# Performance work log

Measured on AMD Instinct MI355X. Metric: run time of the kernel, lower is better.

Reference implementation:

```python
import math
import jax, jax.numpy as jnp
from jax import lax

D_MODEL = 2048
BATCH = 16
SEQ = 2048
DEPTH = 2

CHUNK = 64
EPS = 1e-6
NEG_INF = -1e30
ROPE_THETA = 500000.0

N_HEADS_A = 8
HEAD_DIM = 128
ROT_DIM = HEAD_DIM // 4
N_IDX_HEADS = 8
IDX_DIM = 64
IDX_ROT_DIM = IDX_DIM // 4
TOPK_MAX = 256
Q_BLOCK = 128
WIDTH_A = N_HEADS_A * HEAD_DIM

WIDTH_B = D_MODEL // 4
SSM_GROUP = 16
N_SSM_GROUPS = WIDTH_B // SSM_GROUP
SSM_STATE = 64

WIDTH_C = D_MODEL // 4
POOL_WINDOWS = (2, 4, 8, 16)
POOL_GROUP = WIDTH_C // 4

N_BRANCH = 3

D_FF = 5504
CONV_WIDTH = 3

Q_W = WIDTH_A
K_W = HEAD_DIM
V_W = HEAD_DIM
QI_W = N_IDX_HEADS * IDX_DIM
KI_W = IDX_DIM
WI_W = N_IDX_HEADS
U_W = WIDTH_B
P_W = WIDTH_C
IN_SPLITS = (Q_W, Q_W + K_W, Q_W + K_W + V_W, Q_W + K_W + V_W + QI_W,
             Q_W + K_W + V_W + QI_W + KI_W, Q_W + K_W + V_W + QI_W + KI_W + WI_W,
             Q_W + K_W + V_W + QI_W + KI_W + WI_W + U_W)
D_IN = Q_W + K_W + V_W + QI_W + KI_W + WI_W + U_W + P_W


def rms_norm(x, g):
    xf = x.astype(jnp.float32)
    y = xf * lax.rsqrt(jnp.mean(xf * xf, axis=-1, keepdims=True) + EPS)
    return (y * g.astype(jnp.float32)).astype(x.dtype)


def partial_rope(x, pos, rot_dim):
    half = rot_dim // 2
    inv_freq = ROPE_THETA ** (-jnp.arange(half, dtype=jnp.float32) * (2.0 / rot_dim))
    ang = pos.astype(jnp.float32)[..., None] * inv_freq
    cos = jnp.cos(ang)[:, :, None, :]
    sin = jnp.sin(ang)[:, :, None, :]
    xf = x.astype(jnp.float32)
    x1 = xf[..., :half]
    x2 = xf[..., half:rot_dim]
    out = jnp.concatenate([x1 * cos - x2 * sin, x2 * cos + x1 * sin, xf[..., rot_dim:]], axis=-1)
    return out.astype(x.dtype)


def dsa_attention(q, k, v, qi, ki, wi, n_topk):
    B, L, H, dh = q.shape
    nb = L // Q_BLOCK
    key_pos = jnp.arange(L)
    kf = k.astype(jnp.float32)
    vf = v.astype(jnp.float32)
    kif = ki.astype(jnp.float32)

    def block(args):
        bi, qb, qib, wib = args
        qpos = bi * Q_BLOCK + jnp.arange(Q_BLOCK)
        limit = (qpos // CHUNK + 1) * CHUNK
        admissible = key_pos[None, :] < limit[:, None]
        s = jnp.einsum('bqhd,bsd->bqhs', qib.astype(jnp.float32), kif) * (IDX_DIM ** -0.5)
        idx_score = jnp.einsum('bqhs,bqh->bqs', jax.nn.relu(s), wib.astype(jnp.float32))
        idx_score = jnp.where(admissible[None], idx_score, NEG_INF)
        top_val, top_idx = lax.top_k(idx_score, n_topk)
        valid = top_val > NEG_INF * 0.5
        kg = jax.vmap(lambda kk, ii: kk[ii])(kf, top_idx)
        vg = jax.vmap(lambda vv, ii: vv[ii])(vf, top_idx)
        logits = jnp.einsum('bqhd,bqkd->bqhk', qb.astype(jnp.float32), kg) * (dh ** -0.5)
        logits = jnp.where(valid[:, :, None, :], logits, NEG_INF)
        probs = jax.nn.softmax(logits, axis=-1)
        o = jnp.einsum('bqhk,bqkd->bqhd', probs, vg)
        return o.astype(q.dtype)

    qs = q.reshape(B, nb, Q_BLOCK, H, dh).transpose(1, 0, 2, 3, 4)
    qis = qi.reshape(B, nb, Q_BLOCK, N_IDX_HEADS, IDX_DIM).transpose(1, 0, 2, 3, 4)
    wis = wi.reshape(B, nb, Q_BLOCK, N_IDX_HEADS).transpose(1, 0, 2, 3)
    out = lax.map(block, (jnp.arange(nb), qs, qis, wis))
    return out.transpose(1, 0, 2, 3, 4).reshape(B, L, H * dh)


def s5_mixer(u, a_re, a_im, b_re, b_im, c_re, c_im, d_skip, log_dt, w_glu):
    B, L, _ = u.shape
    G, P, I = N_SSM_GROUPS, SSM_STATE, SSM_GROUP
    f32 = jnp.float32
    uf = u.astype(f32).reshape(B, L, G, I)
    lam = lax.complex(a_re.astype(f32), a_im.astype(f32))
    dt = jnp.exp(log_dt.astype(f32))[:, None]
    lam_bar = jnp.exp(lam * dt)
    b_bar = ((lam_bar - 1.0) / lam)[..., None] * lax.complex(b_re.astype(f32), b_im.astype(f32))
    bu = jnp.einsum('gpi,blgi->blgp', b_bar, uf.astype(jnp.complex64))
    a_elems = jnp.broadcast_to(lam_bar, (1, L, G, P))

    def combine(left, right):
        a_l, b_l = left
        a_r, b_r = right
        return a_r * a_l, a_r * b_l + b_r

    _, states = lax.associative_scan(combine, (a_elems, bu), axis=1)
    c_t = lax.complex(c_re.astype(f32), c_im.astype(f32))
    y = jnp.einsum('gip,blgp->blgi', c_t, states).real + d_skip.astype(f32).reshape(G, I) * uf
    y = jax.nn.gelu(y.reshape(B, L, WIDTH_B))
    y = y * jax.nn.sigmoid(y @ w_glu.astype(f32))
    return y.astype(u.dtype)


def pool_mixer(p, w_pool, pool_scale):
    B, L, _ = p.shape
    pf = p.astype(jnp.float32)
    cs = jnp.pad(jnp.cumsum(pf, axis=1), ((0, 0), (1, 0), (0, 0)))
    t1 = jnp.arange(1, L + 1, dtype=jnp.float32)
    outs = []
    for g, w in enumerate(POOL_WINDOWS):
        sl = slice(g * POOL_GROUP, (g + 1) * POOL_GROUP)
        upper = cs[:, 1:, sl]
        lower = jnp.pad(cs[:, :L + 1 - w, sl], ((0, 0), (w - 1, 0), (0, 0)))
        mean = (upper - lower) / jnp.minimum(t1, float(w))[None, :, None]
        outs.append(mean - pf[:, :, sl])
    pooled = jnp.stack(outs, axis=2)
    y = jnp.einsum('blgi,gio->blgo', pooled, w_pool.astype(jnp.float32)).reshape(B, L, WIDTH_C)
    return (y * pool_scale.astype(jnp.float32)).astype(p.dtype)


def hybrid_mixer(h, positions, n_topk, w_in, g_q, g_k, a_re, a_im, b_re, b_im, c_re, c_im,
                 d_skip, log_dt, w_glu, w_pool, pool_scale, p_a, p_b, p_c, w_gate, b_gate, w_out):
    B, L, _ = h.shape
    proj = h @ w_in
    q, k, v, qi, ki, wi, u, p = jnp.split(proj, IN_SPLITS, axis=-1)
    q = partial_rope(rms_norm(q.reshape(B, L, N_HEADS_A, HEAD_DIM), g_q), positions, ROT_DIM)
    k = partial_rope(rms_norm(k, g_k)[:, :, None, :], positions, ROT_DIM)[:, :, 0]
    qi = partial_rope(qi.reshape(B, L, N_IDX_HEADS, IDX_DIM), positions, IDX_ROT_DIM)
    ki = partial_rope(ki[:, :, None, :], positions, IDX_ROT_DIM)[:, :, 0]
    o_a = dsa_attention(q, k, v, qi, ki, wi * (N_IDX_HEADS ** -0.5), n_topk)
    o_b = s5_mixer(u, a_re, a_im, b_re, b_im, c_re, c_im, d_skip, log_dt, w_glu)
    o_c = pool_mixer(p, w_pool, pool_scale)
    merged = jax.nn.sigmoid(h @ w_gate[0] + b_gate[0]) * (o_a @ p_a)
    merged = merged + jax.nn.sigmoid(h @ w_gate[1] + b_gate[1]) * (o_b @ p_b)
    merged = merged + jax.nn.sigmoid(h @ w_gate[2] + b_gate[2]) * (o_c @ p_c)
    return merged @ w_out


def conv_ffn(h, w_up, conv_w, conv_b, w_down):
    L = h.shape[1]
    a, b = jnp.split(h @ w_up, 2, axis=-1)
    a_pad = jnp.pad(a, ((0, 0), (CONV_WIDTH - 1, 0), (0, 0)))
    a_conv = conv_b + a_pad[:, 0:L] * conv_w[0]
    for j in range(1, CONV_WIDTH):
        a_conv = a_conv + a_pad[:, j:j + L] * conv_w[j]
    return (jax.nn.silu(a_conv) * b) @ w_down


def setup_inputs(seed: int = 0) -> dict:
    key = jax.random.key(seed)
    ks = jax.random.split(key, 40)
    f32 = jnp.float32
    G, P, I = N_SSM_GROUPS, SSM_STATE, SSM_GROUP

    def nrm(k, shape, scale):
        return jax.random.normal(k, shape, f32) * scale

    x = nrm(ks[0], (BATCH, SEQ, D_MODEL), 1.0)
    c = nrm(ks[1], (BATCH, D_MODEL), 1.0)
    offsets = jax.random.randint(ks[2], (BATCH, 1), 0, 64) * CHUNK
    positions = (offsets + jnp.arange(SEQ, dtype=jnp.int32)[None, :]).astype(jnp.int32)
    return {
        "x": x,
        "c": c,
        "positions": positions,
        "w_ada": nrm(ks[3], (DEPTH, D_MODEL, 6 * D_MODEL), 0.5 * D_MODEL ** -0.5),
        "b_ada": nrm(ks[4], (DEPTH, 6 * D_MODEL), 0.02),
        "g_norm1": 1.0 + nrm(ks[5], (DEPTH, D_MODEL), 0.02),
        "g_norm2": 1.0 + nrm(ks[6], (DEPTH, D_MODEL), 0.02),
        "w_in": nrm(ks[7], (DEPTH, D_MODEL, D_IN), D_MODEL ** -0.5),
        "g_q": 1.0 + nrm(ks[8], (DEPTH, HEAD_DIM), 0.02),
        "g_k": 1.0 + nrm(ks[9], (DEPTH, HEAD_DIM), 0.02),
        "a_re": -0.5 * (1.0 + nrm(ks[10], (DEPTH, G, P), 0.01)),
        "a_im": math.pi * jnp.arange(P, dtype=f32)[None, None, :] + nrm(ks[11], (DEPTH, G, P), 0.01),
        "b_re": nrm(ks[12], (DEPTH, G, P, I), (2.0 * I) ** -0.5),
        "b_im": nrm(ks[13], (DEPTH, G, P, I), (2.0 * I) ** -0.5),
        "c_re": nrm(ks[14], (DEPTH, G, I, P), (2.0 * P) ** -0.5),
        "c_im": nrm(ks[15], (DEPTH, G, I, P), (2.0 * P) ** -0.5),
        "d_skip": nrm(ks[16], (DEPTH, WIDTH_B), 1.0),
        "log_dt": jax.random.uniform(ks[17], (DEPTH, G), f32, math.log(1e-3), math.log(1e-1)),
        "w_glu": nrm(ks[18], (DEPTH, WIDTH_B, WIDTH_B), WIDTH_B ** -0.5),
        "w_pool": nrm(ks[19], (DEPTH, 4, POOL_GROUP, POOL_GROUP), POOL_GROUP ** -0.5),
        "pool_scale": 1.0 + nrm(ks[20], (DEPTH, WIDTH_C), 0.02),
        "p_a": nrm(ks[21], (DEPTH, WIDTH_A, D_MODEL), WIDTH_A ** -0.5),
        "p_b": nrm(ks[22], (DEPTH, WIDTH_B, D_MODEL), WIDTH_B ** -0.5),
        "p_c": nrm(ks[23], (DEPTH, WIDTH_C, D_MODEL), WIDTH_C ** -0.5),
        "w_gate": nrm(ks[24], (DEPTH, N_BRANCH, D_MODEL, D_MODEL), D_MODEL ** -0.5),
        "b_gate": nrm(ks[25], (DEPTH, N_BRANCH, D_MODEL), 0.02),
        "w_out": nrm(ks[26], (DEPTH, D_MODEL, D_MODEL), D_MODEL ** -0.5),
        "w_up": nrm(ks[27], (DEPTH, D_MODEL, 2 * D_FF), D_MODEL ** -0.5),
        "conv_w": nrm(ks[28], (DEPTH, CONV_WIDTH, D_FF), CONV_WIDTH ** -0.5),
        "conv_b": nrm(ks[29], (DEPTH, D_FF), 0.02),
        "w_down": nrm(ks[30], (DEPTH, D_FF, D_MODEL), D_FF ** -0.5),
    }


def reference(x, c, positions, w_ada, b_ada, g_norm1, g_norm2, w_in, g_q, g_k, a_re, a_im,
              b_re, b_im, c_re, c_im, d_skip, log_dt, w_glu, w_pool, pool_scale, p_a, p_b, p_c,
              w_gate, b_gate, w_out, w_up, conv_w, conv_b, w_down):
    L = x.shape[1]
    n_topk = min(TOPK_MAX, L // 4)
    c_act = jax.nn.silu(c)
    for l in range(DEPTH):
        mod = c_act @ w_ada[l] + b_ada[l]
        sh1, sc1, gt1, sh2, sc2, gt2 = [m[:, None, :] for m in jnp.split(mod, 6, axis=-1)]
        h = rms_norm(x, g_norm1[l]) * (1.0 + sc1) + sh1
        mix = hybrid_mixer(h, positions, n_topk, w_in[l], g_q[l], g_k[l], a_re[l], a_im[l],
                           b_re[l], b_im[l], c_re[l], c_im[l], d_skip[l], log_dt[l], w_glu[l],
                           w_pool[l], pool_scale[l], p_a[l], p_b[l], p_c[l], w_gate[l],
                           b_gate[l], w_out[l])
        x = x + gt1 * mix
        h = rms_norm(x, g_norm2[l]) * (1.0 + sc2) + sh2
        x = x + gt2 * conv_ffn(h, w_up[l], conv_w[l], conv_b[l], w_down[l])
    return x
```

## Files before the change

kernel.hip:

```cpp
#include <hip/hip_runtime.h>
#include <hip/hip_cooperative_groups.h>
#include <cstdio>
#include <cstdint>
namespace cg = cooperative_groups;

#ifndef MK_PER_PHASE
#define MK_PER_PHASE 0
#endif

typedef unsigned short bf16_t;
typedef short bf16x8 __attribute__((ext_vector_type(8)));
typedef float f32x4 __attribute__((ext_vector_type(4)));
typedef float f32x2 __attribute__((ext_vector_type(2)));
typedef float f32x16 __attribute__((ext_vector_type(16)));
typedef unsigned u32x4 __attribute__((ext_vector_type(4)));
typedef unsigned u32x2 __attribute__((ext_vector_type(2)));
#define LAS __attribute__((address_space(3)))

constexpr int BATCH = 16, SEQ = 2048, DM = 2048, MROWS = BATCH * SEQ, DIN = 2888, DFF = 5504;
constexpr int N1 = 9216;
constexpr float EPS = 1e-6f;
constexpr int NPHASE = 21;

constexpr size_t MiB = 1u << 20;
constexpr size_t WS_MOD = 1 * MiB;
constexpr size_t WS_WI = 3 * MiB;
constexpr size_t WS_W = 4 * MiB;
constexpr size_t W_1CAT = WS_W, W_P = WS_W + 36 * MiB, W_OUT = WS_W + 44 * MiB, W_UP = WS_W + 52 * MiB, W_DOWN = WS_W + 95 * MiB,
                 W_GLU = WS_W + 116 * MiB + MiB / 2, W_POOL = WS_W + 117 * MiB;
constexpr size_t WS_R1 = 122 * MiB;
constexpr size_t WS_Y = WS_R1, WS_POOLED = WS_R1 + 32 * MiB;
constexpr size_t WS_R2 = 250 * MiB;
constexpr size_t WS_OCAT = 634 * MiB;
constexpr size_t WS_SA = WS_OCAT, WS_SB = WS_OCAT + 44 * MiB;
constexpr size_t WS_KN = 762 * MiB, WS_V = 770 * MiB, WS_QI = 778 * MiB, WS_KI = 810 * MiB, WS_U = 814 * MiB, WS_P = 846 * MiB, WS_END = 878 * MiB;
constexpr int LDS_BYTES = 155648;

__device__ __forceinline__ unsigned f2bf(float f) { unsigned u = __float_as_uint(f); return (u + 0x7fffu + ((u >> 16) & 1u)) >> 16; }
__device__ __forceinline__ unsigned pk2(float lo, float hi) { return f2bf(lo) | (f2bf(hi) << 16); }
__device__ __forceinline__ float bflo(unsigned u) { return __uint_as_float(u << 16); }
__device__ __forceinline__ float bfhi(unsigned u) { return __uint_as_float(u & 0xffff0000u); }
__device__ __forceinline__ float bf1(bf16_t b) { return __uint_as_float(((unsigned)b) << 16); }
__device__ __forceinline__ float sigmoidf_(float x) { return 1.f / (1.f + __expf(-x)); }
__device__ __forceinline__ float siluf_(float x) { return x / (1.f + __expf(-x)); }
__device__ __forceinline__ float gelu_tanh(float x) { const float z = 0.7978845608028654f * (x + 0.044715f * x * x * x); const float t = 1.f - 2.f / (1.f + __expf(2.f * z)); return 0.5f * x * (1.f + t); }
__device__ __forceinline__ uint4 pack8(f32x4 a, f32x4 b) { uint4 r; r.x = pk2(a[0], a[1]); r.y = pk2(a[2], a[3]); r.z = pk2(b[0], b[1]); r.w = pk2(b[2], b[3]); return r; }
__device__ __forceinline__ void unpack8(uint4 v, float* f) { f[0] = bflo(v.x); f[1] = bfhi(v.x); f[2] = bflo(v.y); f[3] = bfhi(v.y); f[4] = bflo(v.z); f[5] = bfhi(v.z); f[6] = bflo(v.w); f[7] = bfhi(v.w); }
#define LDS_FENCE() asm volatile("s_waitcnt lgkmcnt(0)" ::: "memory")
__device__ __forceinline__ int fresh_tid(int wv) { int l = (int)__builtin_amdgcn_mbcnt_hi(~0u, __builtin_amdgcn_mbcnt_lo(~0u, 0u)); asm volatile("" : "+v"(l)); return (wv << 6) | l; }

namespace pg8 {
constexpr int BM = 256, BK = 64, HALF = 128, HTB = HALF * BK * 2, STAGE_BYTES = 8 * HTB, NXCD = 8, WGM = 8;
__host__ __device__ __forceinline__ int lds_byte(int r, int c) { const int st = (r >> 4) * 2 + (c >> 5), rr = r & 15, cc = c & 31, ob = rr * 64 + cc * 2; return st * 1024 + (ob ^ (((ob >> 9) & 1) << 5)); }
__host__ __device__ __forceinline__ void stage_rc(int b, int& R, int& C) { const int st = b / 1024, sb = b % 1024, swz = sb ^ (((sb >> 9) & 1) << 5); R = (st >> 1) * 16 + swz / 64; C = (st & 1) * 32 + (swz % 64) / 2; }
__host__ __device__ __forceinline__ int perm32(int rho) { const int n = rho >> 4, i = rho & 15; return 8 * (i >> 2) + 4 * n + (i & 3); }
struct Unit { int pm, pn; };
struct Gemm { const bf16_t* A; const bf16_t* Bt; int M, N, K, lda, ldb; int asplit; size_t aoff; };
struct StaticOrder {
    int nM, nN, nwg, G, c;
    __device__ void init(int M, int N, int G_, int c_) { nM = M / BM; nN = N / BM; nwg = nM * nN; G = G_; c = c_; }
    __device__ bool next(int i, Unit& u) const {
        const long L = (long)i * G + c; if (L >= nwg) return false;
        int wgid = (int)L; { const int q = nwg / NXCD, r = nwg % NXCD, xcd = wgid % NXCD, off = wgid / NXCD; wgid = (xcd < r ? xcd * (q + 1) : r * (q + 1) + (xcd - r) * q) + off; }
        const int nig = WGM * nN, gid = wgid / nig, fm = gid * WGM, gsz = (nM - fm) < WGM ? (nM - fm) : WGM;
        u.pm = fm + ((wgid % nig) % gsz); u.pn = (wgid % nig) / gsz; return true;
    }
};
template <class Epi, class Sched>
__device__ __forceinline__ void gemm_phase(LAS unsigned char* lds, const Gemm g, const Sched& S, const Epi& E, const int WV) {
// ... 318 lines not shown
            for (int b = 0; b < 16; ++b)
#pragma unroll
                for (int j = 0; j < 4; ++j) part[(ks * 16 + b) * 96 + cg4 * 4 + j] = acc[b][j];
        }
        __syncthreads();
        for (int o = tid; o < 1536; o += 512) { const int b = o / 96, cc = o % 96; float s = 0.f;
#pragma unroll
            for (int k2 = 0; k2 < 16; ++k2) s += part[(k2 * 16 + b) * 96 + cc];
            mod[((size_t)l * 16 + b) * 12288 + n0 + cc] = s + a.in[I_BADA][l * 12288 + n0 + cc]; }
        __syncthreads();
    }
}

struct CvtJob { const float* src; bf16_t* dst; int ldS, cbase, cend, kbase, ldD, mode, r0, cs0, kd0; };
__device__ __forceinline__ CvtJob cvt_decode(const Args& a, int l, int t) {
    unsigned char* ws = a.ws; CvtJob J; int ncols, nkt, idx; J.mode = 0; J.r0 = 0; J.kd0 = 0; J.cs0 = 0;
    if (t < 960) { idx = t; J.src = a.in[I_WIN] + (size_t)l * DM * DIN; J.ldS = DIN; ncols = 1864; nkt = 32; J.dst = (bf16_t*)(ws + W_1CAT); J.ldD = 2048; J.mode = 2; }
    else if (t < 1472) { idx = t - 960; J.src = a.in[I_WIN] + (size_t)l * DM * DIN; J.ldS = DIN; J.cs0 = 1864; ncols = 1024; nkt = 32; J.dst = (bf16_t*)(ws + W_1CAT); J.ldD = 2048; J.r0 = 2048; J.mode = 2; }
    else if (t < 4544) { idx = t - 1472; const int gi = idx >> 10; idx &= 1023; J.src = a.in[I_WGATE] + ((size_t)l * 3 + gi) * DM * DM; J.ldS = DM; ncols = 2048; nkt = 32; J.dst = (bf16_t*)(ws + W_1CAT); J.ldD = 2048; J.r0 = 3072 + 2048 * gi; J.mode = 2; }
    else if (t < 5056) { idx = t - 4544; J.src = a.in[I_PA] + (size_t)l * 1024 * DM; J.ldS = DM; ncols = 2048; nkt = 16; J.dst = (bf16_t*)(ws + W_P); J.ldD = 2048; }
    else if (t < 5312) { idx = t - 5056; J.src = a.in[I_PB] + (size_t)l * 512 * DM; J.ldS = DM; ncols = 2048; nkt = 8; J.dst = (bf16_t*)(ws + W_P); J.ldD = 2048; J.kd0 = 1024; }
    else if (t < 5568) { idx = t - 5312; J.src = a.in[I_PC] + (size_t)l * 512 * DM; J.ldS = DM; ncols = 2048; nkt = 8; J.dst = (bf16_t*)(ws + W_P); J.ldD = 2048; J.kd0 = 1536; }
    else if (t < 6592) { idx = t - 5568; J.src = a.in[I_WOUT] + (size_t)l * DM * DM; J.ldS = DM; ncols = 2048; nkt = 32; J.dst = (bf16_t*)(ws + W_OUT); J.ldD = 2048; }
    else if (t < 12096) { idx = t - 6592; J.src = a.in[I_WUP] + (size_t)l * DM * 2 * DFF; J.ldS = 2 * DFF; ncols = 2 * DFF; nkt = 32; J.dst = (bf16_t*)(ws + W_UP); J.ldD = 2048; J.mode = 1; }
    else if (t < 14848) { idx = t - 12096; J.src = a.in[I_WDOWN] + (size_t)l * DFF * DM; J.ldS = DM; ncols = 2048; nkt = 86; J.dst = (bf16_t*)(ws + W_DOWN); J.ldD = DFF; }
    else { idx = t - 14848; J.src = a.in[I_WGLU] + (size_t)l * 512 * 512; J.ldS = 512; ncols = 512; nkt = 8; J.dst = (bf16_t*)(ws + W_GLU); J.ldD = 512; }
    const int tn = idx / nkt, tk = idx - tn * nkt;
    J.cbase = J.cs0 + tn * 64; J.cend = J.cs0 + ncols; J.kbase = tk * 64; return J;
}
__device__ __forceinline__ void phase_cvt(const Args& a, int l, unsigned char* lds, const int WV) {
    const int TI = fresh_tid(WV);
    float* T = (float*)lds;
    const int tid = TI, ty = tid >> 4, tx = tid & 15;
    for (int t4 = blockIdx.x * 4; t4 < 14912; t4 += gridDim.x * 4) {
        f32x4 v[4][2];
#pragma unroll
        for (int q = 0; q < 4; ++q) { const CvtJob J = cvt_decode(a, l, t4 + q);
#pragma unroll
            for (int ps = 0; ps < 2; ++ps) { const int k = ty + ps * 32, c = J.cbase + tx * 4;
                v[q][ps] = (f32x4){0.f, 0.f, 0.f, 0.f};
                if (c < J.cend) v[q][ps] = *(const f32x4*)(J.src + (size_t)(J.kbase + k) * J.ldS + c); } }
#pragma unroll
        for (int q = 0; q < 4; ++q)
#pragma unroll
            for (int ps = 0; ps < 2; ++ps) { float* tp = T + q * (64 * 65) + (ty + ps * 32) * 65 + tx * 4; tp[0] = v[q][ps][0]; tp[1] = v[q][ps][1]; tp[2] = v[q][ps][2]; tp[3] = v[q][ps][3]; }
        __syncthreads();
#pragma unroll
        for (int q = 0; q < 4; ++q) { const CvtJob J = cvt_decode(a, l, t4 + q);
            const int n = tid >> 3, kq = tid & 7, c = J.cbase + n;
            if (c < J.cend) {
                float f[8];
#pragma unroll
                for (int j = 0; j < 8; ++j) f[j] = T[q * (64 * 65) + (kq * 8 + j) * 65 + n];
                int row;
                if (J.mode == 0) row = J.r0 + (c - J.cs0);
                else if (J.mode == 2) { const int r_ = J.r0 + (c - J.cs0), ct = r_ & 255; row = (r_ & ~255) | (((ct >> 5) & 1) << 7) | ((ct >> 6) << 5) | (ct & 31); }
                else { const int bj = c >= DFF ? 1 : 0, ch = c - bj * DFF; row = (ch >> 7) * 256 + bj * 128 + (ch & 127); }
                uint4 o; o.x = pk2(f[0], f[1]); o.y = pk2(f[2], f[3]); o.z = pk2(f[4], f[5]); o.w = pk2(f[6], f[7]);
                *(uint4*)(J.dst + (size_t)row * J.ldD + J.kd0 + J.kbase + kq * 8) = o;
            } }
        __syncthreads();
    }
    bf16_t* wp = (bf16_t*)(a.ws + W_POOL); const float* wsrc = a.in[I_WPOOL] + (size_t)l * 4 * 128 * 128;
    for (int i = blockIdx.x * 512 + TI; i < 512 * 512; i += gridDim.x * 512) { const int n = i >> 9, k = i & 511, g = n >> 7;
        const float v = ((k >> 7) == g) ? wsrc[(g * 128 + (k & 127)) * 128 + (n & 127)] : 0.f; wp[i] = (bf16_t)f2bf(v); }
}

__device__ __forceinline__ void phase_norm(const float* xin, const float* g, const float* modl, int shoff, int scoff, bf16_t* out, const int WV) {
    const int TI = fresh_tid(WV);
    const int lane = TI & 63, wave = TI >> 6;
    for (int r = blockIdx.x * 8 + wave; r < MROWS; r += gridDim.x * 8) {
        const f32x4* xp = (const f32x4*)(xin + (size_t)r * DM); f32x4 v[8]; float ssq = 0.f;
#pragma unroll
        for (int j = 0; j < 8; ++j) { v[j] = xp[j * 64 + lane]; ssq += v[j][0] * v[j][0] + v[j][1] * v[j][1] + v[j][2] * v[j][2] + v[j][3] * v[j][3]; }
        ssq = wave_sum(ssq);
        const float rinv = rsqrtf(ssq * (1.f / DM) + EPS);
        const float* mb = modl + (size_t)(r >> 11) * 12288;
#pragma unroll
        for (int j = 0; j < 8; ++j) { const int col = j * 256 + lane * 4;
            const f32x4 g4 = *(const f32x4*)(g + col), sc = *(const f32x4*)(mb + scoff + col), sh = *(const f32x4*)(mb + shoff + col);
            f32x4 y;
// ... 54 lines not shown
        LDS_FENCE();
        rmsrope128(ocat + (size_t)r * 2048 + hd * 128 + sub * 16, true, gq, sub, cs);
        rmsrope128(kn + (size_t)r * 128 + sub * 16, lane < 8, gk, sub, cs);
        rope64(qi + (size_t)r * 512 + hd * 64 + sub * 8, true, sub, cs + 32);
        rope64(ki + (size_t)r * 64 + sub * 8, lane < 8, sub, cs + 32);
        LDS_FENCE();
    }
}

__device__ __forceinline__ void s5_unit(const Args& a, int l, int b, int g, unsigned char* lds, const int WV) {
    const int TI = fresh_tid(WV);
    const int lane = TI & 63, wave = __builtin_amdgcn_readfirstlane(TI >> 6), p = lane;
    float* E = (float*)lds;
    float* ust = (float*)(lds + 16384 + wave * 4096);
    bf16_t* sst = (bf16_t*)(lds + 49152 + wave * 4352);
    const bf16_t* U = (const bf16_t*)(a.ws + WS_U); bf16_t* Y = (bf16_t*)(a.ws + WS_Y);
    const int gp = (l * 32 + g) * 64 + p;
    const float are = a.in[I_ARE][gp], aim = a.in[I_AIM][gp], dt = expf(a.in[I_LOGDT][l * 32 + g]);
    const float mag = expf(are * dt);
    float ang = aim * dt; { const float n = rintf(ang * 0.15915494309189535f); ang = fmaf(-n, 6.28318548202514648f, ang); ang = fmaf(n, 1.7484555e-7f, ang); }
    const float lre = mag * cosf(ang), lim = mag * sinf(ang);
    float Bre[16], Bim[16];
    { const float nr = lre - 1.f, ni = lim, den = 1.f / (are * are + aim * aim); const float cr = (nr * are + ni * aim) * den, ci = (ni * are - nr * aim) * den;
#pragma unroll
        for (int j = 0; j < 16; ++j) { const float br = a.in[I_BRE][(size_t)gp * 16 + j], bi = a.in[I_BIM][(size_t)gp * 16 + j]; Bre[j] = cr * br - ci * bi; Bim[j] = cr * bi + ci * br; } }
    bf16x8 Cf[4];
    { const int i = lane & 15;
#pragma unroll
        for (int ks = 0; ks < 4; ++ks)
#pragma unroll
            for (int j = 0; j < 8; ++j) { const int k = ks * 32 + (lane >> 4) * 8 + j, pp = k >> 1; const size_t ci = ((size_t)(l * 32 + g) * 16 + i) * 64 + pp;
                const float v = (k & 1) ? -a.in[I_CIM][ci] : a.in[I_CRE][ci]; Cf[ks][j] = (short)f2bf(v); } }
    const float dsk = a.in[I_DSKIP][l * 512 + g * 16 + (lane & 15)];
    f32x2 Bv[16];
#pragma unroll
    for (int j = 0; j < 16; ++j) Bv[j] = (f32x2){Bre[j], Bim[j]};
    const f32x2 lre2 = {lre, lre}, lim2 = {lim, lim};
#define S5_STEP(t_) do { f32x2 bu0 = {0.f, 0.f}, bu1 = {0.f, 0.f}; \
        _Pragma("unroll") for (int k_ = 0; k_ < 8; ++k_) { const unsigned w_ = (unsigned)__builtin_amdgcn_readlane((int)upk[k_], (t_)); \
            const float ul_ = __uint_as_float(w_ << 16), uh_ = __uint_as_float(w_ & 0xffff0000u); \
            bu0 = __builtin_elementwise_fma(Bv[2 * k_], (f32x2){ul_, ul_}, bu0); bu1 = __builtin_elementwise_fma(Bv[2 * k_ + 1], (f32x2){uh_, uh_}, bu1); } \
        const f32x2 sw_ = {-st[1], st[0]}; \
        st = __builtin_elementwise_fma(st, lre2, __builtin_elementwise_fma(sw_, lim2, bu0 + bu1)); } while (0)
#pragma unroll 1
    for (int cc = 0; cc < 4; ++cc) {
        const int chunk = wave * 4 + cc, t0 = chunk * 64;
        unsigned upk[8];
        { const bf16_t* up = U + (size_t)(b * 2048 + t0 + lane) * 512 + g * 16; const uint4 q0 = *(const uint4*)up, q1 = *(const uint4*)(up + 8);
            upk[0] = q0.x; upk[1] = q0.y; upk[2] = q0.z; upk[3] = q0.w; upk[4] = q1.x; upk[5] = q1.y; upk[6] = q1.z; upk[7] = q1.w; }
        f32x2 st = {0.f, 0.f};
#pragma unroll 4
        for (int t = 0; t < 64; ++t) S5_STEP(t);
        E[(chunk * 64 + p) * 2] = st[0]; E[(chunk * 64 + p) * 2 + 1] = st[1];
    }
    __syncthreads();
    if (wave == 0) {
        float pr = lre, pi = lim;
#pragma unroll
        for (int q = 0; q < 6; ++q) { const float nr = pr * pr - pi * pi, pp_ = pr * pi, ni = pp_ + pp_; pr = nr; pi = ni; }
        float sr = 0.f, si = 0.f;
        for (int c = 0; c < 32; ++c) { const float er = E[(c * 64 + p) * 2], ei = E[(c * 64 + p) * 2 + 1]; E[(c * 64 + p) * 2] = sr; E[(c * 64 + p) * 2 + 1] = si;
            const float nr = pr * sr - pi * si + er, ni = pr * si + pi * sr + ei; sr = nr; si = ni; }
    }
    __syncthreads();
#pragma unroll 1
    for (int cc = 0; cc < 4; ++cc) {
        const int chunk = wave * 4 + cc, t0 = chunk * 64;
        unsigned upk[8];
        { const bf16_t* up = U + (size_t)(b * 2048 + t0 + lane) * 512 + g * 16; const uint4 q0 = *(const uint4*)up, q1 = *(const uint4*)(up + 8);
            upk[0] = q0.x; upk[1] = q0.y; upk[2] = q0.z; upk[3] = q0.w; upk[4] = q1.x; upk[5] = q1.y; upk[6] = q1.z; upk[7] = q1.w;
            float f[16]; unpack8(q0, f); unpack8(q1, f + 8);
#pragma unroll
            for (int q = 0; q < 4; ++q) *(f32x4*)(ust + lane * 16 + q * 4) = (f32x4){f[q * 4], f[q * 4 + 1], f[q * 4 + 2], f[q * 4 + 3]}; }
        f32x2 st = {E[(chunk * 64 + p) * 2], E[(chunk * 64 + p) * 2 + 1]};
#pragma unroll 1
        for (int sb = 0; sb < 4; ++sb) {
#pragma unroll 4
            for (int tt = 0; tt < 16; ++tt) { S5_STEP(sb * 16 + tt);
                *(unsigned*)(sst + tt * 136 + 2 * p) = pk2(st[0], st[1]);
            }
            LDS_FENCE();
            f32x4 acc = {0.f, 0.f, 0.f, 0.f};
#pragma unroll
            for (int ks = 0; ks < 4; ++ks) { const bf16x8 af = *(const bf16x8*)(sst + (lane & 15) * 136 + ks * 32 + (lane >> 4) * 8);
                acc = __builtin_amdgcn_mfma_f32_16x16x32_bf16(af, Cf[ks], acc, 0, 0, 0); }
#pragma unroll
            for (int r = 0; r < 4; ++r) { const int t = sb * 16 + (lane >> 4) * 4 + r, i = lane & 15;
                const float y = gelu_tanh(acc[r] + dsk * ust[t * 16 + i]);
                Y[(size_t)(b * 2048 + t0 + t) * 512 + g * 16 + i] = (bf16_t)f2bf(y); }
            LDS_FENCE();
        }
    }
    __syncthreads();
#undef S5_STEP
}

__device__ __forceinline__ void pool_unit(const Args& a, int b, int chunk, unsigned char* lds, const int WV) {
    const int TI = fresh_tid(WV);
    bf16_t* T = (bf16_t*)lds;
    const int t0 = chunk * 64;
    const bf16_t* P = (const bf16_t*)(a.ws + WS_P) + (size_t)b * 2048 * 512; bf16_t* O = (bf16_t*)(a.ws + WS_POOLED) + (size_t)b * 2048 * 512;
    __syncthreads();
    for (int i = TI; i < 80 * 64; i += 512) { const int r = i >> 6, c8 = i & 63, t = t0 - 16 + r;
        uint4 v = make_uint4(0u, 0u, 0u, 0u); if (t >= 0) v = *(const uint4*)(P + (size_t)t * 512 + c8 * 8);
        *(uint4*)(T + r * 512 + c8 * 8) = v; }
    __syncthreads();
    const int c = TI, w = 2 << (c >> 7);
    float s = 0.f;
    for (int k = 1; k <= w; ++k) s += bf1(T[(16 - k) * 512 + c]);
#pragma unroll 4
    for (int t = 0; t < 64; ++t) { const float pv = bf1(T[(16 + t) * 512 + c]); s += pv; s -= bf1(T[(16 + t - w) * 512 + c]);
        const int tt = t0 + t + 1; const float mean = s / (float)(tt < w ? tt : w); O[(size_t)(t0 + t) * 512 + c] = (bf16_t)f2bf(mean - pv); }
}

__device__ __forceinline__ unsigned sortkey(float x) { const unsigned u = __float_as_uint(x); return (u & 0x80000000u) ? ~u : (u | 0x80000000u); }
__device__ __forceinline__ void dsa_unit(const Args& a, int b, int tq, unsigned char* lds, const int WV, bf16_t* obase, const int ostride, const int parts) {
    const int TI = fresh_tid(WV);
    int tid = TI;
    int lane = tid & 63; const int wave = WV;
    float* sc = (float*)lds;
    unsigned short* sel = (unsigned short*)(lds + 131072);
    float* wis = (float*)(lds + 131072 + 8192);
    bf16_t* ocat = (bf16_t*)(a.ws + WS_OCAT); const bf16_t* Kn = (const bf16_t*)(a.ws + WS_KN); const bf16_t* V = (const bf16_t*)(a.ws + WS_V);
    const bf16_t* QI = (const bf16_t*)(a.ws + WS_QI); const bf16_t* KI = (const bf16_t*)(a.ws + WS_KI); const float* WI = (const float*)(a.ws + WS_WI);
    const int t0 = tq * 16, row0 = b * 2048 + t0, limit = ((t0 >> 6) + 1) << 6, nkt = limit >> 5, nsel = limit < 256 ? limit : 256;
    __syncthreads();
    if (tid < 128) wis[tid] = WI[(size_t)row0 * 8 + tid];
    __syncthreads();
    if (parts & 1)
    {
        const int g = lane >> 5, c32 = lane & 31;
        bf16x8 Af[4][4];
#pragma unroll
        for (int rb = 0; rb < 4; ++rb) { const int R = rb * 32 + c32; const bf16_t* qp = QI + (size_t)(row0 + (R >> 3)) * 512 + (R & 7) * 64 + g * 8;
#pragma unroll
            for (int s = 0; s < 4; ++s) Af[rb][s] = *(const bf16x8*)(qp + s * 16); }
        bf16x8 Bn[4];
        { const bf16_t* kp0 = KI + (size_t)(b * 2048 + wave * 32 + c32) * 64 + g * 8;
#pragma unroll
            for (int s = 0; s < 4; ++s) Bn[s] = *(const bf16x8*)(kp0 + s * 16); }
#pragma unroll 1
        for (int kt = wave; kt < nkt; kt += 8) {
            bf16x8 Bf[4];
#pragma unroll
            for (int s = 0; s < 4; ++s) Bf[s] = Bn[s];
            if (kt + 8 < nkt) { const bf16_t* kp = KI + (size_t)(b * 2048 + (kt + 8) * 32 + c32) * 64 + g * 8;
#pragma unroll
                for (int s = 0; s < 4; ++s) Bn[s] = *(const bf16x8*)(kp + s * 16); }
#pragma unroll
            for (int rb = 0; rb < 4; ++rb) {
                f32x16 acc;
#pragma unroll
                for (int i = 0; i < 16; ++i) acc[i] = 0.f;
#pragma unroll
                for (int s = 0; s < 4; ++s) acc = __builtin_amdgcn_mfma_f32_32x32x16_bf16(Af[rb][s], Bf[s], acc, 0, 0, 0);
#pragma unroll
                for (int j = 0; j < 4; ++j) { const int q = rb * 4 + j; const f32x4 w4 = *(const f32x4*)(wis + q * 8 + 4 * g);
                    float sp = fmaxf(acc[4 * j], 0.f) * w4[0] + fmaxf(acc[4 * j + 1], 0.f) * w4[1] + fmaxf(acc[4 * j + 2], 0.f) * w4[2] + fmaxf(acc[4 * j + 3], 0.f) * w4[3];
                    sp += __shfl_xor(sp, 32);
                    if (g == 0) sc[q * 2048 + kt * 32 + c32] = sp; }
            }
        }
    }
    __syncthreads();
    lane = fresh_tid(WV) & 63;
    const unsigned long long ltmask = (1ull << lane) - 1ull;
    for (int qq = 0; qq < 2; ++qq) {
        const int q = wave * 2 + qq; unsigned short* sq = sel + q * 256;
        if (limit <= 256 || !(parts & 2)) { for (int j = lane; j < nsel; j += 64) sq[j] = (unsigned short)j; }
        else {
            unsigned key[32];
#pragma unroll
            for (int j = 0; j < 32; ++j) { const int idx = j * 64 + lane; key[j] = (idx < limit) ? sortkey(sc[q * 2048 + idx]) : 0u; }
            unsigned T = 0u;
            for (int bit = 31; bit >= 0; --bit) { const unsigned cand = T | (1u << bit); int cnt = 0;
#pragma unroll
                for (int j = 0; j < 32; ++j) cnt += __popcll(__ballot(key[j] >= cand));
                if (cnt >= 256) { T = cand; if (cnt == 256) break; } }
            int cgt = 0;
#pragma unroll
            for (int j = 0; j < 32; ++j) cgt += __popcll(__ballot(key[j] > T));
            const int need = 256 - cgt; int ob = 0, tb = 0;
#pragma unroll
            for (int j = 0; j < 32; ++j) { const bool gt = key[j] > T, eq = key[j] == T; const unsigned long long me = __ballot(eq);
                const int pe = tb + __popcll(me & ltmask); const bool take = gt || (eq && pe < need); const unsigned long long mt = __ballot(take);
                if (take) sq[ob + __popcll(mt & ltmask)] = (unsigned short)(j * 64 + lane);
                ob += __popcll(mt); tb += __popcll(me); }
        }
    }
    __syncthreads();
    lane = fresh_tid(WV) & 63;
    float* Pw = (float*)lds + wave * 2048;
    const int g4 = lane >> 4, hh = lane & 15;
#pragma unroll 1
    for (int qq = 0; qq < 2; ++qq) {
        const int q = wave * 2 + qq; const size_t row = (size_t)(row0 + q); const unsigned short* sq = sel + q * 256;
        bf16x8 Qf[4];
#pragma unroll
        for (int s = 0; s < 4; ++s) Qf[s] = *(const bf16x8*)(ocat + row * 2048 + (hh & 7) * 128 + g4 * 8 + s * 32);
        float lg[16][4];
#pragma unroll
        for (int kg = 0; kg < 4; ++kg) {
            if (kg * 64 < nsel) {
                bf16x8 kf[4][4];
#pragma unroll
                for (int k4 = 0; k4 < 4; ++k4) { const int idx = sq[(kg * 4 + k4) * 16 + hh]; const bf16_t* kp = Kn + (size_t)(b * 2048 + idx) * 128 + g4 * 8;
#pragma unroll
                    for (int s = 0; s < 4; ++s) kf[k4][s] = *(const bf16x8*)(kp + s * 32); }
#pragma unroll
                for (int k4 = 0; k4 < 4; ++k4) { f32x4 c = {0.f, 0.f, 0.f, 0.f};
#pragma unroll
                    for (int s = 0; s < 4; ++s) c = __builtin_amdgcn_mfma_f32_16x16x32_bf16(kf[k4][s], Qf[s], c, 0, 0, 0);
#pragma unroll
                    for (int r = 0; r < 4; ++r) lg[kg * 4 + k4][r] = c[r] * 0.08838834764831845f; }
            } else {
#pragma unroll
                for (int k4 = 0; k4 < 4; ++k4)
#pragma unroll
                    for (int r = 0; r < 4; ++r) lg[kg * 4 + k4][r] = -1e30f;
            }
        }
// ... 156 lines not shown
#pragma unroll
                    for (unsigned j = 0; j < 16; ++j) { const unsigned c = xb_ld(&bar[XB_XCNT(j)]); sum += c; cnt += (c > 0u) ? 1u : 0u; mine = (j == x) ? c : mine; }
                    if (sum == G) break;
                    __builtin_amdgcn_s_sleep(1); if (++sp > (1u << 22)) break; }
                nloc = mine > 0u ? mine : 1u; nx = cnt > 0u ? cnt : 1u; st[0] = nloc; st[1] = nx;
            }
            const unsigned old = xb_add(&bar[XB_XSUB(x)], 1u);
            const unsigned gen = old / nloc;
            if (old + 1u == (gen + 1u) * nloc) {
                __builtin_amdgcn_fence(__ATOMIC_RELEASE, "agent");
                asm volatile("s_waitcnt vmcnt(0)" ::: "memory");
                const unsigned og = xb_add(&bar[XB_TOP], 1u);
                const unsigned tg = og / nx;
                if (og + 1u == (tg + 1u) * nx) xb_add(&bar[XB_TOPGEN], 1u);
                else XB_SPIN(xb_ld(&bar[XB_TOPGEN]) == tg);
                __builtin_amdgcn_fence(__ATOMIC_ACQUIRE, "agent");
                xb_add(&bar[XB_XGEN(x)], 1u);
                asm volatile("s_waitcnt vmcnt(0)" ::: "memory");
            } else {
                XB_SPIN(xb_ld(&bar[XB_XGEN(x)]) == gen);
                __builtin_amdgcn_fence(__ATOMIC_ACQUIRE, "agent");
                asm volatile("s_waitcnt vmcnt(0)" ::: "memory");
            }
        }
    }
    __syncthreads();
}

__global__ void __launch_bounds__(512, 2) mega_fwd(Args a) {
    extern __shared__ __attribute__((aligned(16))) unsigned char lds[];
    cg::grid_group grid = cg::this_grid();
    const int wave_id = __builtin_amdgcn_readfirstlane((int)(threadIdx.x >> 6));
    const int ph_lo = a.ph_lo, ph_hi = a.ph_hi;
    volatile LAS unsigned* xst = (volatile LAS unsigned*)((LAS unsigned char*)lds + 150016);
    if (threadIdx.x == 0) { xst[0] = 0u; xst[1] = 0u; (void)xb_add((unsigned*)(__attribute__((address_space(1))) unsigned*)a.ws + XB_XCNT(xb_xcc_id()), 1u); }
    __syncthreads();
    for (int ph = ph_lo; ph < ph_hi; ++ph) {
        const __attribute__((address_space(4))) Args* kp = (const __attribute__((address_space(4))) Args*)__builtin_amdgcn_kernarg_segment_ptr();
        asm volatile("" : "+s"(kp));
        Args la;
#pragma unroll
        for (int i = 0; i < 31; ++i) la.in[i] = (const float*)(const __attribute__((address_space(1))) float*)kp->in[i];
        la.ws = (unsigned char*)(__attribute__((address_space(1))) unsigned char*)kp->ws;
        la.out = (float*)(__attribute__((address_space(1))) float*)kp->out;
        la.ph_lo = ph_lo; la.ph_hi = ph_hi;
#ifdef REP_MASK
        if (ph > 0 && ((REP_MASK >> ((ph - 1) % 10)) & 1)) { run_phase(la, ph, lds, wave_id, true); grid.sync(); }
#endif
        run_phase(la, ph, lds, wave_id, false);
        if (ph + 1 < ph_hi) {
            if (ph == ph_lo) grid.sync();
            else grid_bar((unsigned*)la.ws, xst, wave_id);
        }
    }
}

extern "C" void kernel_launch(void* const* d_in, const int* in_sizes, int n_in, void* d_out, int out_size, void* d_ws, size_t ws_size, hipStream_t stream) {
    static int grid = 0;
    if (grid == 0) {
        int dev = 0, cus = 0, per_cu = 0;
        if (n_in != 31 || ws_size < WS_END) { fprintf(stderr, "kernel_launch: unexpected n_in %d / ws %zu\n", n_in, ws_size); grid = -1; return; }
        hipGetDevice(&dev); hipDeviceGetAttribute(&cus, hipDeviceAttributeMultiprocessorCount, dev);
        if (hipFuncSetAttribute((const void*)mega_fwd, hipFuncAttributeMaxDynamicSharedMemorySize, LDS_BYTES) != hipSuccess) { fprintf(stderr, "kernel_launch: hipFuncSetAttribute failed\n"); grid = -1; return; }
        if (hipOccupancyMaxActiveBlocksPerMultiprocessor(&per_cu, (const void*)mega_fwd, 512, LDS_BYTES) != hipSuccess || per_cu < 1) { fprintf(stderr, "kernel_launch: occupancy query says %d blocks/CU\n", per_cu); per_cu = 1; }
        (void)hipGetLastError();
        grid = cus > 0 ? cus : 256;
    }
// ... 20 lines not shown
```

Baseline: 10.77 ms.

## Compute S5 input drive with MFMA, size top-k selection to limit, widen cvt batches

The S5 scan now computes the B·u input drive for each 16-step sub-block with bf16 MFMA into an LDS buffer, replacing per-step readlane FMAs. The recurrence becomes a scalar complex update that reads that buffer. Top-k selection is moved into a template sized to the causal limit, so early query blocks scan fewer registers. Weight conversion handles 8 tiles per iteration instead of 4, which grows LDS use to 160 KiB and moves the barrier-state slot. Side effects are a small precision loss from bf16-rounded B and higher LDS pressure, which may reduce occupancy.

```diff
diff --git a/kernel.hip b/kernel.hip
--- a/kernel.hip
+++ b/kernel.hip
@@ -34,7 +34,7 @@
 constexpr size_t WS_OCAT = 634 * MiB;
 constexpr size_t WS_SA = WS_OCAT, WS_SB = WS_OCAT + 44 * MiB;
 constexpr size_t WS_KN = 762 * MiB, WS_V = 770 * MiB, WS_QI = 778 * MiB, WS_KI = 810 * MiB, WS_U = 814 * MiB, WS_P = 846 * MiB, WS_END = 878 * MiB;
-constexpr int LDS_BYTES = 155648;
+constexpr int LDS_BYTES = 163840;
 
 __device__ __forceinline__ unsigned f2bf(float f) { unsigned u = __float_as_uint(f); return (u + 0x7fffu + ((u >> 16) & 1u)) >> 16; }
 __device__ __forceinline__ unsigned pk2(float lo, float hi) { return f2bf(lo) | (f2bf(hi) << 16); }
@@ -419,21 +419,21 @@
     const int TI = fresh_tid(WV);
     float* T = (float*)lds;
     const int tid = TI, ty = tid >> 4, tx = tid & 15;
-    for (int t4 = blockIdx.x * 4; t4 < 14912; t4 += gridDim.x * 4) {
-        f32x4 v[4][2];
-#pragma unroll
-        for (int q = 0; q < 4; ++q) { const CvtJob J = cvt_decode(a, l, t4 + q);
+    for (int t4 = blockIdx.x * 8; t4 < 14912; t4 += gridDim.x * 8) {
+        f32x4 v[8][2];
+#pragma unroll
+        for (int q = 0; q < 8; ++q) { const CvtJob J = cvt_decode(a, l, t4 + q);
 #pragma unroll
             for (int ps = 0; ps < 2; ++ps) { const int k = ty + ps * 32, c = J.cbase + tx * 4;
                 v[q][ps] = (f32x4){0.f, 0.f, 0.f, 0.f};
                 if (c < J.cend) v[q][ps] = *(const f32x4*)(J.src + (size_t)(J.kbase + k) * J.ldS + c); } }
 #pragma unroll
-        for (int q = 0; q < 4; ++q)
+        for (int q = 0; q < 8; ++q)
 #pragma unroll
             for (int ps = 0; ps < 2; ++ps) { float* tp = T + q * (64 * 65) + (ty + ps * 32) * 65 + tx * 4; tp[0] = v[q][ps][0]; tp[1] = v[q][ps][1]; tp[2] = v[q][ps][2]; tp[3] = v[q][ps][3]; }
         __syncthreads();
 #pragma unroll
-        for (int q = 0; q < 4; ++q) { const CvtJob J = cvt_decode(a, l, t4 + q);
+        for (int q = 0; q < 8; ++q) { const CvtJob J = cvt_decode(a, l, t4 + q);
             const int n = tid >> 3, kq = tid & 7, c = J.cbase + n;
             if (c < J.cend) {
                 float f[8];
@@ -554,26 +554,39 @@
             for (int j = 0; j < 8; ++j) { const int k = ks * 32 + (lane >> 4) * 8 + j, pp = k >> 1; const size_t ci = ((size_t)(l * 32 + g) * 16 + i) * 64 + pp;
                 const float v = (k & 1) ? -a.in[I_CIM][ci] : a.in[I_CRE][ci]; Cf[ks][j] = (short)f2bf(v); } }
     const float dsk = a.in[I_DSKIP][l * 512 + g * 16 + (lane & 15)];
-    f32x2 Bv[16];
-#pragma unroll
-    for (int j = 0; j < 16; ++j) Bv[j] = (f32x2){Bre[j], Bim[j]};
-    const f32x2 lre2 = {lre, lre}, lim2 = {lim, lim};
-#define S5_STEP(t_) do { f32x2 bu0 = {0.f, 0.f}, bu1 = {0.f, 0.f}; \
-        _Pragma("unroll") for (int k_ = 0; k_ < 8; ++k_) { const unsigned w_ = (unsigned)__builtin_amdgcn_readlane((int)upk[k_], (t_)); \
-            const float ul_ = __uint_as_float(w_ << 16), uh_ = __uint_as_float(w_ & 0xffff0000u); \
-            bu0 = __builtin_elementwise_fma(Bv[2 * k_], (f32x2){ul_, ul_}, bu0); bu1 = __builtin_elementwise_fma(Bv[2 * k_ + 1], (f32x2){uh_, uh_}, bu1); } \
-        const f32x2 sw_ = {-st[1], st[0]}; \
-        st = __builtin_elementwise_fma(st, lre2, __builtin_elementwise_fma(sw_, lim2, bu0 + bu1)); } while (0)
+    bf16_t* Bl = (bf16_t*)(lds + 83968);
+    float* bus = (float*)(lds + 88064 + wave * 8448);
+    if (wave == 0) {
+#pragma unroll
+        for (int q = 0; q < 2; ++q) { uint4 o_; o_.x = pk2(Bre[q * 8], Bre[q * 8 + 1]); o_.y = pk2(Bre[q * 8 + 2], Bre[q * 8 + 3]); o_.z = pk2(Bre[q * 8 + 4], Bre[q * 8 + 5]); o_.w = pk2(Bre[q * 8 + 6], Bre[q * 8 + 7]);
+            *(uint4*)(Bl + p * 16 + q * 8) = o_;
+            uint4 i_; i_.x = pk2(Bim[q * 8], Bim[q * 8 + 1]); i_.y = pk2(Bim[q * 8 + 2], Bim[q * 8 + 3]); i_.z = pk2(Bim[q * 8 + 4], Bim[q * 8 + 5]); i_.w = pk2(Bim[q * 8 + 6], Bim[q * 8 + 7]);
+            *(uint4*)(Bl + (64 + p) * 16 + q * 8) = i_; }
+    }
+    __syncthreads();
+    const int l15 = lane & 15, lg4 = lane >> 4;
+    bf16x8 Bf[8];
+#pragma unroll
+    for (int nb = 0; nb < 8; ++nb) { u32x4 t_ = {0u, 0u, 0u, 0u}; if (lg4 < 2) t_ = *(const u32x4*)(Bl + (nb * 16 + l15) * 16 + lg4 * 8); Bf[nb] = __builtin_bit_cast(bf16x8, t_); }
+#define S5_BU(t0_, sb_) do { u32x4 a_ = {0u, 0u, 0u, 0u}; if (lg4 < 2) a_ = *(const u32x4*)(U + (size_t)(b * 2048 + (t0_) + (sb_) * 16 + l15) * 512 + g * 16 + lg4 * 8); \
+        const bf16x8 af_ = __builtin_bit_cast(bf16x8, a_); \
+        _Pragma("unroll") for (int nb = 0; nb < 8; ++nb) { const f32x4 c_ = __builtin_amdgcn_mfma_f32_16x16x32_bf16(af_, Bf[nb], (f32x4){0.f, 0.f, 0.f, 0.f}, 0, 0, 0); \
+            _Pragma("unroll") for (int r = 0; r < 4; ++r) bus[(lg4 * 4 + r) * 132 + nb * 16 + l15] = c_[r]; } \
+        LDS_FENCE(); } while (0)
+#define S5_STEP(tt_) do { const float br_ = bus[(tt_) * 132 + p], bi_ = bus[(tt_) * 132 + 64 + p]; \
+        const float nre_ = lre * sre - lim * sim + br_, nim_ = lre * sim + lim * sre + bi_; sre = nre_; sim = nim_; } while (0)
 #pragma unroll 1
     for (int cc = 0; cc < 4; ++cc) {
         const int chunk = wave * 4 + cc, t0 = chunk * 64;
-        unsigned upk[8];
-        { const bf16_t* up = U + (size_t)(b * 2048 + t0 + lane) * 512 + g * 16; const uint4 q0 = *(const uint4*)up, q1 = *(const uint4*)(up + 8);
-            upk[0] = q0.x; upk[1] = q0.y; upk[2] = q0.z; upk[3] = q0.w; upk[4] = q1.x; upk[5] = q1.y; upk[6] = q1.z; upk[7] = q1.w; }
-        f32x2 st = {0.f, 0.f};
+        float sre = 0.f, sim = 0.f;
+#pragma unroll 1
+        for (int sb = 0; sb < 4; ++sb) {
+            S5_BU(t0, sb);
 #pragma unroll 4
-        for (int t = 0; t < 64; ++t) S5_STEP(t);
-        E[(chunk * 64 + p) * 2] = st[0]; E[(chunk * 64 + p) * 2 + 1] = st[1];
+            for (int tt = 0; tt < 16; ++tt) S5_STEP(tt);
+            LDS_FENCE();
+        }
+        E[(chunk * 64 + p) * 2] = sre; E[(chunk * 64 + p) * 2 + 1] = sim;
     }
     __syncthreads();
     if (wave == 0) {
@@ -588,18 +601,17 @@
 #pragma unroll 1
     for (int cc = 0; cc < 4; ++cc) {
         const int chunk = wave * 4 + cc, t0 = chunk * 64;
-        unsigned upk[8];
         { const bf16_t* up = U + (size_t)(b * 2048 + t0 + lane) * 512 + g * 16; const uint4 q0 = *(const uint4*)up, q1 = *(const uint4*)(up + 8);
-            upk[0] = q0.x; upk[1] = q0.y; upk[2] = q0.z; upk[3] = q0.w; upk[4] = q1.x; upk[5] = q1.y; upk[6] = q1.z; upk[7] = q1.w;
             float f[16]; unpack8(q0, f); unpack8(q1, f + 8);
 #pragma unroll
             for (int q = 0; q < 4; ++q) *(f32x4*)(ust + lane * 16 + q * 4) = (f32x4){f[q * 4], f[q * 4 + 1], f[q * 4 + 2], f[q * 4 + 3]}; }
-        f32x2 st = {E[(chunk * 64 + p) * 2], E[(chunk * 64 + p) * 2 + 1]};
+        float sre = E[(chunk * 64 + p) * 2], sim = E[(chunk * 64 + p) * 2 + 1];
 #pragma unroll 1
         for (int sb = 0; sb < 4; ++sb) {
+            S5_BU(t0, sb);
 #pragma unroll 4
-            for (int tt = 0; tt < 16; ++tt) { S5_STEP(sb * 16 + tt);
-                *(unsigned*)(sst + tt * 136 + 2 * p) = pk2(st[0], st[1]);
+            for (int tt = 0; tt < 16; ++tt) { S5_STEP(tt);
+                *(unsigned*)(sst + tt * 136 + 2 * p) = pk2(sre, sim);
             }
             LDS_FENCE();
             f32x4 acc = {0.f, 0.f, 0.f, 0.f};
@@ -615,6 +627,7 @@
     }
     __syncthreads();
 #undef S5_STEP
+#undef S5_BU
 }
 
 __device__ __forceinline__ void pool_unit(const Args& a, int b, int chunk, unsigned char* lds, const int WV) {
@@ -636,6 +649,27 @@
 }
 
 __device__ __forceinline__ unsigned sortkey(float x) { const unsigned u = __float_as_uint(x); return (u & 0x80000000u) ? ~u : (u | 0x80000000u); }
+template <int NJ>
+__device__ __forceinline__ void select256(const float* scq, int limit, unsigned short* sq, int lane) {
+    const unsigned long long ltmask = (1ull << lane) - 1ull;
+    unsigned key[NJ];
+#pragma unroll
+    for (int j = 0; j < NJ; ++j) { const int idx = j * 64 + lane; key[j] = (idx < limit) ? sortkey(scq[idx]) : 0u; }
+    unsigned T = 0u;
+    for (int bit = 31; bit >= 0; --bit) { const unsigned cand = T | (1u << bit); int cnt = 0;
+#pragma unroll
+        for (int j = 0; j < NJ; ++j) cnt += __popcll(__ballot(key[j] >= cand));
+        if (cnt >= 256) { T = cand; if (cnt == 256) break; } }
+    int cgt = 0;
+#pragma unroll
+    for (int j = 0; j < NJ; ++j) cgt += __popcll(__ballot(key[j] > T));
+    const int need = 256 - cgt; int ob = 0, tb = 0;
+#pragma unroll
+    for (int j = 0; j < NJ; ++j) { const bool gt = key[j] > T, eq = key[j] == T; const unsigned long long me = __ballot(eq);
+        const int pe = tb + __popcll(me & ltmask); const bool take = gt || (eq && pe < need); const unsigned long long mt = __ballot(take);
+        if (take) sq[ob + __popcll(mt & ltmask)] = (unsigned short)(j * 64 + lane);
+        ob += __popcll(mt); tb += __popcll(me); }
+}
 __device__ __forceinline__ void dsa_unit(const Args& a, int b, int tq, unsigned char* lds, const int WV, bf16_t* obase, const int ostride, const int parts) {
     const int TI = fresh_tid(WV);
     int tid = TI;
@@ -686,29 +720,13 @@
     }
     __syncthreads();
     lane = fresh_tid(WV) & 63;
-    const unsigned long long ltmask = (1ull << lane) - 1ull;
     for (int qq = 0; qq < 2; ++qq) {
         const int q = wave * 2 + qq; unsigned short* sq = sel + q * 256;
         if (limit <= 256 || !(parts & 2)) { for (int j = lane; j < nsel; j += 64) sq[j] = (unsigned short)j; }
-        else {
-            unsigned key[32];
-#pragma unroll
-            for (int j = 0; j < 32; ++j) { const int idx = j * 64 + lane; key[j] = (idx < limit) ? sortkey(sc[q * 2048 + idx]) : 0u; }
-            unsigned T = 0u;
-            for (int bit = 31; bit >= 0; --bit) { const unsigned cand = T | (1u << bit); int cnt = 0;
-#pragma unroll
-                for (int j = 0; j < 32; ++j) cnt += __popcll(__ballot(key[j] >= cand));
-                if (cnt >= 256) { T = cand; if (cnt == 256) break; } }
-            int cgt = 0;
-#pragma unroll
-            for (int j = 0; j < 32; ++j) cgt += __popcll(__ballot(key[j] > T));
-            const int need = 256 - cgt; int ob = 0, tb = 0;
-#pragma unroll
-            for (int j = 0; j < 32; ++j) { const bool gt = key[j] > T, eq = key[j] == T; const unsigned long long me = __ballot(eq);
-                const int pe = tb + __popcll(me & ltmask); const bool take = gt || (eq && pe < need); const unsigned long long mt = __ballot(take);
-                if (take) sq[ob + __popcll(mt & ltmask)] = (unsigned short)(j * 64 + lane);
-                ob += __popcll(mt); tb += __popcll(me); }
-        }
+        else if (limit <= 512) select256<8>(sc + q * 2048, limit, sq, lane);
+        else if (limit <= 1024) select256<16>(sc + q * 2048, limit, sq, lane);
+        else if (limit <= 1536) select256<24>(sc + q * 2048, limit, sq, lane);
+        else select256<32>(sc + q * 2048, limit, sq, lane);
     }
     __syncthreads();
     lane = fresh_tid(WV) & 63;
@@ -931,7 +949,7 @@
     cg::grid_group grid = cg::this_grid();
     const int wave_id = __builtin_amdgcn_readfirstlane((int)(threadIdx.x >> 6));
     const int ph_lo = a.ph_lo, ph_hi = a.ph_hi;
-    volatile LAS unsigned* xst = (volatile LAS unsigned*)((LAS unsigned char*)lds + 150016);
+    volatile LAS unsigned* xst = (volatile LAS unsigned*)((LAS unsigned char*)lds + 163776);
     if (threadIdx.x == 0) { xst[0] = 0u; xst[1] = 0u; (void)xb_add((unsigned*)(__attribute__((address_space(1))) unsigned*)a.ws + XB_XCNT(xb_xcc_id()), 1u); }
     __syncthreads();
     for (int ph = ph_lo; ph < ph_hi; ++ph) {
```

After: 10.44 ms. -3.0%, faster.
